# Performance work log

Measured on AMD Instinct MI355X. Metric: run time of the kernel, lower is better.

The kernel has to match this reference:

```python
import math
import jax, jax.numpy as jnp
from jax import lax

D_MODEL = 1024
BATCH = 8
SEQ = 8192
DEPTH = 1
DEC_BATCH = 8
DEC_SEQ = 2048

D_SSM = D_MODEL // 2
SSM_GROUP = 16
N_SSM_GROUPS = D_SSM // SSM_GROUP
SSM_STATE = 64
D_HYENA = D_MODEL - D_SSM
HYENA_ORDER = 2
HYENA_SHORT = 3
HYENA_BANDS = 8
HYENA_POS_DIM = 1 + 2 * HYENA_BANDS
HYENA_FILTER_HIDDEN = 64
HYENA_TIME_SCALE = 4096.0
HYENA_MAX_PERIOD = 10000.0
N_FILTERS = HYENA_ORDER * 2 * D_HYENA
D_IN = D_SSM + (HYENA_ORDER + 1) * D_HYENA
D_FF = 128 * math.ceil(8 * D_MODEL / 3 / 128)
LN_EPS = 1e-5
RMS_EPS = 1e-6
FILTER_EPS = 1e-6
DEEPNORM_ALPHA = (2.0 * DEPTH) ** 0.25
DEEPNORM_BETA = (8.0 * DEPTH) ** -0.25


F32 = jnp.float32


def _layer_norm(x, g, b):
    xf = x.astype(F32)
    mu = jnp.mean(xf, axis=-1, keepdims=True)
    xc = xf - mu
    var = jnp.mean(xc * xc, axis=-1, keepdims=True)
    return (xc * lax.rsqrt(var + LN_EPS) * g.astype(F32) + b.astype(F32)).astype(x.dtype)


def _rms_norm(x, g, dtype):
    xf = x.astype(F32)
    ms = jnp.mean(xf * xf, axis=-1, keepdims=True)
    return (xf * lax.rsqrt(ms + RMS_EPS) * g.astype(F32)).astype(dtype)


def _swiglu(x, w_gate, w_up, w_down):
    return (jax.nn.silu(x @ w_gate) * (x @ w_up)) @ w_down


def _ffn_sublayer(x, w_gate, w_up, w_down, ln_g, ln_b):
    return _layer_norm(DEEPNORM_ALPHA * x + 0.5 * _swiglu(x, w_gate, w_up, w_down), ln_g, ln_b)


def _short_conv(x, w, b):
    L = x.shape[1]
    pad = HYENA_SHORT // 2
    xp = jnp.pad(x, ((0, 0), (pad, pad), (0, 0)))
    y = b
    for j in range(HYENA_SHORT):
        y = y + xp[:, j:j + L] * w[j]
    return y


def _complex_linear_combine(e1, e2):
    a1r, a1i, b1r, b1i = e1
    a2r, a2i, b2r, b2i = e2
    ar = a2r * a1r - a2i * a1i
    ai = a2r * a1i + a2i * a1r
    br = a2r * b1r - a2i * b1i + b2r
    bi = a2r * b1i + a2i * b1r + b2i
    return ar, ai, br, bi


def _s5_discretize(lam_re, lam_im, log_step, b_re, b_im):
    step = jnp.exp(log_step)[:, None]
    mag = jnp.exp(lam_re * step)
    ar = mag * jnp.cos(lam_im * step)
    ai = mag * jnp.sin(lam_im * step)
    nr = ar - 1.0
    ni = ai
    den = lam_re * lam_re + lam_im * lam_im
    qr = (nr * lam_re + ni * lam_im) / den
    qi = (ni * lam_re - nr * lam_im) / den
    bbr = qr[..., None] * b_re - qi[..., None] * b_im
    bbi = qr[..., None] * b_im + qi[..., None] * b_re
    return ar, ai, bbr, bbi


def _s5_scan(u, ar, ai, bbr, bbi, c_re, c_im, reverse):
    L = u.shape[0]
    bur = jnp.einsum('lgh,gph->lgp', u, bbr)
    bui = jnp.einsum('lgh,gph->lgp', u, bbi)
    a_r = jnp.broadcast_to(ar, (L,) + ar.shape)
    a_i = jnp.broadcast_to(ai, (L,) + ai.shape)
    _, _, hr, hi = lax.associative_scan(_complex_linear_combine, (a_r, a_i, bur, bui),
                                        reverse=reverse, axis=0)
    return jnp.einsum('lgp,ghp->lgh', hr, c_re) - jnp.einsum('lgp,ghp->lgh', hi, c_im)


def _s5_mixer(u, lam_re, lam_im, log_step, b_re, b_im, c_re, c_im, d):
    nb, L, _ = u.shape
    ug = u.astype(F32).reshape(nb, L, N_SSM_GROUPS, SSM_GROUP)
    lam_re, lam_im, log_step = lam_re.astype(F32), lam_im.astype(F32), log_step.astype(F32)
    b_re, b_im, c_re, c_im = b_re.astype(F32), b_im.astype(F32), c_re.astype(F32), c_im.astype(F32)
    d = d.astype(F32)
    fwd = _s5_discretize(lam_re[0], lam_im[0], log_step[0], b_re[0], b_im[0])
    bwd = _s5_discretize(lam_re[1], lam_im[1], log_step[1], b_re[1], b_im[1])

    def one_sequence(us):
        yf = _s5_scan(us, *fwd, c_re[0], c_im[0], False)
        yb = _s5_scan(us, *bwd, c_re[1], c_im[1], True)
        return yf + yb + d * us

    y = lax.map(one_sequence, ug)
    return y.reshape(nb, L, D_SSM)


def _hyena_filter_spectrum(L, w1, b1, w2, b2, w3, sin_freq, log_decay):
    w1, b1, w2, b2, w3 = (a.astype(F32) for a in (w1, b1, w2, b2, w3))
    sin_freq, log_decay = sin_freq.astype(F32), log_decay.astype(F32)
    t = jnp.arange(L, dtype=F32)
    t_lin = t / HYENA_TIME_SCALE
    omega = jnp.exp(-math.log(HYENA_MAX_PERIOD) * jnp.arange(HYENA_BANDS, dtype=F32) / HYENA_BANDS)
    ang = t[:, None] * omega[None, :]
    feats = jnp.concatenate([t_lin[:, None], jnp.sin(ang), jnp.cos(ang)], axis=-1)
    hdn = jnp.sin(sin_freq[0] * (feats @ w1 + b1))
    hdn = jnp.sin(sin_freq[1] * (hdn @ w2 + b2))
    filt = (hdn @ w3) * jnp.exp(-t_lin[:, None] * jnp.exp(log_decay)[None, :])
    filt = filt.reshape(L, HYENA_ORDER, 2, D_HYENA)
    fwd = filt[:, :, 0]
    bwd = filt[:, :, 1]
    k = jnp.concatenate([fwd, jnp.zeros((1, HYENA_ORDER, D_HYENA), F32), bwd[:0:-1]], axis=0)
    k = k / (jnp.sum(jnp.abs(k), axis=0, keepdims=True) + FILTER_EPS)
    return jnp.fft.rfft(k, axis=0)


def _hyena_mixer(v, gates, k_f, bias):
    L = v.shape[1]
    n = 2 * L
    z = v
    for o in range(HYENA_ORDER):
        zf = jnp.fft.rfft(z, n=n, axis=1)
        y = jnp.fft.irfft(zf * k_f[None, :, o], n=n, axis=1)[:, :L]
        z = gates[o] * (y + bias[o] * z)
    return z


def _mixing_sublayer(h, w_in,
                     ssm_lam_re, ssm_lam_im, ssm_log_step, ssm_b_re, ssm_b_im, ssm_c_re, ssm_c_im,
                     ssm_d, ssm_glu_w, ssm_glu_b, ssm_norm_g,
                     hy_short_w, hy_short_b, hy_filt_w1, hy_filt_b1, hy_filt_w2, hy_filt_b2,
                     hy_filt_w3, hy_sin_freq, hy_log_decay, hy_bias, hy_norm_g, w_out):
    proj = h @ w_in
    u = proj[..., :D_SSM]
    hy = _short_conv(proj[..., D_SSM:], hy_short_w, hy_short_b).astype(F32)
    v = hy[..., :D_HYENA]
    gates = [hy[..., D_HYENA * (o + 1):D_HYENA * (o + 2)] for o in range(HYENA_ORDER)]

    y_ssm = _s5_mixer(u, ssm_lam_re, ssm_lam_im, ssm_log_step, ssm_b_re, ssm_b_im,
                      ssm_c_re, ssm_c_im, ssm_d)
    g = jax.nn.gelu(y_ssm)
    y_ssm = g * jax.nn.sigmoid(g @ ssm_glu_w.astype(F32) + ssm_glu_b.astype(F32))

    k_f = _hyena_filter_spectrum(h.shape[1], hy_filt_w1, hy_filt_b1, hy_filt_w2, hy_filt_b2,
                                 hy_filt_w3, hy_sin_freq, hy_log_decay)
    y_hy = _hyena_mixer(v, gates, k_f, hy_bias.astype(F32))

    mixed = jnp.concatenate([_rms_norm(y_ssm, ssm_norm_g, h.dtype),
                             _rms_norm(y_hy, hy_norm_g, h.dtype)], axis=-1)
    return mixed @ w_out


def _run_trunk(x, ffn1_w_gate, ffn1_w_up, ffn1_w_down, ln1_g, ln1_b, w_in,
               ssm_lam_re, ssm_lam_im, ssm_log_step, ssm_b_re, ssm_b_im, ssm_c_re, ssm_c_im,
               ssm_d, ssm_glu_w, ssm_glu_b, ssm_norm_g,
               hy_short_w, hy_short_b, hy_filt_w1, hy_filt_b1, hy_filt_w2, hy_filt_b2, hy_filt_w3,
               hy_sin_freq, hy_log_decay, hy_bias, hy_norm_g, w_out, ln2_g, ln2_b,
               ffn2_w_gate, ffn2_w_up, ffn2_w_down, ln3_g, ln3_b):
    for l in range(DEPTH):
        x = _ffn_sublayer(x, ffn1_w_gate[l], ffn1_w_up[l], ffn1_w_down[l], ln1_g[l], ln1_b[l])
        mix = _mixing_sublayer(x, w_in[l],
                               ssm_lam_re[l], ssm_lam_im[l], ssm_log_step[l], ssm_b_re[l], ssm_b_im[l],
                               ssm_c_re[l], ssm_c_im[l], ssm_d[l], ssm_glu_w[l], ssm_glu_b[l], ssm_norm_g[l],
                               hy_short_w[l], hy_short_b[l], hy_filt_w1[l], hy_filt_b1[l], hy_filt_w2[l],
                               hy_filt_b2[l], hy_filt_w3[l], hy_sin_freq[l], hy_log_decay[l], hy_bias[l],
                               hy_norm_g[l], w_out[l])
        x = _layer_norm(DEEPNORM_ALPHA * x + mix, ln2_g[l], ln2_b[l])
        x = _ffn_sublayer(x, ffn2_w_gate[l], ffn2_w_up[l], ffn2_w_down[l], ln3_g[l], ln3_b[l])
    return x


def setup_inputs(seed: int = 0) -> dict:
    key = jax.random.key(seed)
    ks = iter(jax.random.split(key, 48))
    nrm = lambda shape, scale: scale * jax.random.normal(next(ks), shape, F32)
    G, H, P = N_SSM_GROUPS, SSM_GROUP, SSM_STATE
    Dp = DEPTH

    x_prompt = jax.random.normal(next(ks), (BATCH, SEQ, D_MODEL), F32)
    x_sample = jax.random.normal(next(ks), (DEC_BATCH, DEC_SEQ, D_MODEL), F32)

    ffn1_w_gate = nrm((Dp, D_MODEL, D_FF), D_MODEL ** -0.5)
    ffn1_w_up = nrm((Dp, D_MODEL, D_FF), D_MODEL ** -0.5)
    ffn1_w_down = nrm((Dp, D_FF, D_MODEL), DEEPNORM_BETA * D_FF ** -0.5)
    ln1_g = 1.0 + nrm((Dp, D_MODEL), 0.02)
    ln1_b = nrm((Dp, D_MODEL), 0.02)

    w_in = nrm((Dp, D_MODEL, D_IN), D_MODEL ** -0.5)

    ssm_lam_re = -0.5 + nrm((Dp, 2, G, P), 0.01)
    ssm_lam_im = jnp.pi * jnp.arange(P, dtype=F32) + nrm((Dp, 2, G, P), 0.01)
    ssm_log_step = jax.random.uniform(next(ks), (Dp, 2, G), F32, math.log(1e-3), math.log(1e-1))
    ssm_b_re = nrm((Dp, 2, G, P, H), (2.0 * H) ** -0.5)
    ssm_b_im = nrm((Dp, 2, G, P, H), (2.0 * H) ** -0.5)
    ssm_c_re = nrm((Dp, 2, G, H, P), (2.0 * P) ** -0.5)
    ssm_c_im = nrm((Dp, 2, G, H, P), (2.0 * P) ** -0.5)
    ssm_d = nrm((Dp, G, H), 1.0)
    ssm_glu_w = nrm((Dp, D_SSM, D_SSM), D_SSM ** -0.5)
    ssm_glu_b = nrm((Dp, D_SSM), 0.02)
    ssm_norm_g = 1.0 + nrm((Dp, D_SSM), 0.02)

    hy_short_w = nrm((Dp, HYENA_SHORT, (HYENA_ORDER + 1) * D_HYENA), HYENA_SHORT ** -0.5)
    hy_short_b = nrm((Dp, (HYENA_ORDER + 1) * D_HYENA), 0.02)
# ... rest of the reference not shown
```

## Files before the change

### kernel.hip

```cpp
#include <hip/hip_runtime.h>
#include <hip/hip_cooperative_groups.h>
#include <cstdio>
#include <cstdint>
namespace cg = cooperative_groups;

#define LAS __attribute__((address_space(3)))
typedef unsigned short bf16_t;
typedef short bf16x8 __attribute__((ext_vector_type(8)));
typedef float f32x4 __attribute__((ext_vector_type(4)));
typedef float f32x2 __attribute__((ext_vector_type(2)));
typedef float f32x16 __attribute__((ext_vector_type(16)));
typedef unsigned u32x4 __attribute__((ext_vector_type(4)));
typedef unsigned u32x2 __attribute__((ext_vector_type(2)));
struct __attribute__((packed, aligned(4))) U4A4 { unsigned x, y, z, w; };

constexpr int MP = 65536, MS = 16384, MT = 81920, DM = 1024, FF = 2816, DIN = 2048;
constexpr int LP = 8192, LS = 2048;
constexpr int NCHUNK = MT / 16;
constexpr float ALPHA = 1.189207115002721f;
constexpr float LN_EPS = 1e-5f, RMS_EPS = 1e-6f, FILTER_EPS = 1e-6f;
constexpr int NTHREADS = 512, NWAVES = 8;
constexpr int LDS_BYTES = 147456;

constexpr size_t MiB = 1u << 20;
constexpr size_t WS_WGU1 = 0 * MiB, WS_WD1 = 12 * MiB, WS_WIN = 18 * MiB, WS_WGLU = 22 * MiB, WS_WOUT = 23 * MiB, WS_WGU2 = 25 * MiB, WS_WD2 = 36 * MiB;
constexpr size_t WS_WEND = 42 * MiB, WS_WMAT = 46 * MiB, WS_SCAN = 54 * MiB, WS_PART = 55 * MiB  ;
constexpr size_t WS_XB = 58 * MiB;
constexpr size_t WS_H = 218 * MiB;
constexpr size_t WS_YHY = 658 * MiB;
constexpr size_t WS_FRAW = 738 * MiB;
constexpr size_t WS_FP = 802 * MiB;
constexpr size_t WS_FS = 868 * MiB;
constexpr size_t WS_END = 886 * MiB;

__device__ __forceinline__ unsigned f2bf(float f) { unsigned u = __builtin_bit_cast(unsigned, f); return (u + 0x7fffu + ((u >> 16) & 1u)) >> 16; }
__device__ __forceinline__ unsigned pk2(float lo, float hi) { return f2bf(lo) | (f2bf(hi) << 16); }
__device__ __forceinline__ float bf_lo(unsigned u) { return __builtin_bit_cast(float, u << 16); }
__device__ __forceinline__ float bf_hi(unsigned u) { return __builtin_bit_cast(float, u & 0xffff0000u); }
__device__ __forceinline__ float bf2f(bf16_t h) { return __builtin_bit_cast(float, (unsigned)h << 16); }
__device__ __forceinline__ float wave_sum(float v) {
#pragma unroll
    for (int o = 1; o < 64; o <<= 1) v += __shfl_xor(v, o);
    return v;
}
#define LDS_WAIT() asm volatile("s_waitcnt lgkmcnt(0)" ::: "memory")

namespace pg8 {
constexpr int BM = 256, BK = 64, HALF = 128, HTB = HALF * BK * 2, NXCD = 8, WGM = 8;
__device__ __forceinline__ int lds_byte(int r, int c) { const int st = (r >> 4) * 2 + (c >> 5), rr = r & 15, cc = c & 31, ob = rr * 64 + cc * 2; return st * 1024 + (ob ^ (((ob >> 9) & 1) << 5)); }
__device__ __forceinline__ void stage_rc(int b, int& R, int& C) { const int st = b / 1024, sb = b % 1024, swz = sb ^ (((sb >> 9) & 1) << 5); R = (st >> 1) * 16 + swz / 64; C = (st & 1) * 32 + (swz % 64) / 2; }
__device__ __forceinline__ int perm32(int rho) { const int n = rho >> 4, i = rho & 15; return 8 * (i >> 2) + 4 * n + (i & 3); }
struct Unit { int pm, pn; };
struct Gemm { const bf16_t* A; const bf16_t* Bt; int K, lda, ldb; };
struct StaticOrder {
    int nM, nN, nwg, G, c;
    __device__ void init(int M, int N, int G_, int c_) { nM = M / BM; nN = N / BM; nwg = nM * nN; G = G_; c = c_; }
    __device__ bool next(int i, Unit& u) const {
        const long L = (long)i * G + c; if (L >= nwg) return false;
        int wgid = (int)L; { const int q = nwg / NXCD, r = nwg % NXCD, xcd = wgid % NXCD, off = wgid / NXCD; wgid = (xcd < r ? xcd * (q + 1) : r * (q + 1) + (xcd - r) * q) + off; }
        const int nig = WGM * nN, gid = wgid / nig, fm = gid * WGM, gsz = (nM - fm) < WGM ? (nM - fm) : WGM;
        u.pm = fm + ((wgid % nig) % gsz); u.pn = (wgid % nig) / gsz; return true;
    }
};
struct GroupOrder {
    int G, c;
    __device__ bool next(int i, Unit& u) const { const int L = i * G + c; if (L >= 640) return false; u.pm = L; u.pn = L / 20; return true; }
};

template <class Epi, class Sched, bool ALIGN_EPI>
// ... 57 lines not shown
            PG8_LDA(At, 1, 1); PG8_STAGE(PG8_SB(1, 0), b3, voffB); PG8_STAGE(PG8_SB(1, 1), b3 + hstepB, voffB); PG8_STAGE(PG8_SA(1, 0), a3, voffA);
            PG8_WAIT_V(8); PG8_WAIT_L(0); PG8_BAR; PG8_MMA(1, 0, At, B0); PG8_MMA(1, 1, At, B1); PG8_BAR; PG8_SCHED;
        }
        if constexpr (ALIGN_EPI) { if (wr == 0) PG8_BAR; }
        { int l2 = threadIdx.x; asm volatile("" : "+v"(l2)); E(acc, cur, wr, wc, l2 & 15, (l2 >> 4) & 3); }
        if (!has_next) break;
#pragma unroll
        for (int a = 0; a < 2; ++a)
#pragma unroll
            for (int b = 0; b < 2; ++b)
#pragma unroll
                for (int m = 0; m < 4; ++m)
#pragma unroll
                    for (int n = 0; n < 2; ++n) acc[a][b][m][n] = (f32x4){0.f, 0.f, 0.f, 0.f};
        cur = nxt; cA = nA; cB = nB; ++ui;
        if constexpr (ALIGN_EPI) { if (wr == 1) PG8_BAR; }
    }
    PG8_WAIT_V(0);
    if constexpr (!ALIGN_EPI) { if (wr == 0) PG8_BAR; }
    PG8_BAR;
#undef PG8_SA
#undef PG8_SB
#undef PG8_STAGE
#undef PG8_LDA
#undef PG8_LDB
#undef PG8_MMA
#undef PG8_WAIT_V
#undef PG8_WAIT_L
#undef PG8_BAR
#undef PG8_SCHED
}

typedef f32x4 Acc[2][2][4][2];
__device__ __forceinline__ float sigmoidf(float x) { return 1.f / (1.f + __expf(-x)); }
__device__ __forceinline__ float gelu_tanh(float x) { const float z = 0.7978845608028654f * (x + 0.044715f * x * x * x); return x * sigmoidf(2.f * z); }
__device__ __forceinline__ u32x4 pack8(const f32x4 a, const f32x4 b) { u32x4 w; w.x = pk2(a[0], a[1]); w.y = pk2(a[2], a[3]); w.z = pk2(b[0], b[1]); w.w = pk2(b[2], b[3]); return w; }

template <class T> __device__ __forceinline__ T* gp(const void* base, unsigned byteoff) { return (T*)((char*)base + byteoff); }
struct EpiSwiGLU {
    bf16_t* H;
    __device__ __forceinline__ void operator()(const Acc& acc, const Unit& u, int wr, int wc, int fr, int fq) const {
        const int row0 = u.pm * BM + wr * 64 + fr, hid = u.pn * 128 + wc * 32 + 8 * fq;
        const unsigned off0 = (unsigned)(row0 * FF + hid) * 2u;
#pragma unroll
        for (int ai = 0; ai < 2; ++ai)
#pragma unroll
            for (int m = 0; m < 4; ++m) {
                f32x4 o[2];
#pragma unroll
                for (int n = 0; n < 2; ++n)
#pragma unroll
                    for (int j = 0; j < 4; ++j) { const float gt = acc[ai][0][m][n][j], up = acc[ai][1][m][n][j]; o[n][j] = gt * sigmoidf(gt) * up; }
                *gp<u32x4>(H, off0 + (unsigned)((ai * HALF + m * 16) * FF) * 2u) = pack8(o[0], o[1]);
            }
    }
};
struct EpiResid {
    const float* x0; const float* x1; float* out; float s;
    __device__ __forceinline__ void operator()(const Acc& acc, const Unit& u, int wr, int wc, int fr, int fq) const {
        const int row0 = u.pm * BM + wr * 64 + fr, col0 = u.pn * BM + wc * 32 + 8 * fq;
        const bool lo = u.pm * BM < MP;
        const float* xb = lo ? x0 : x1;
        const unsigned xoff0 = (unsigned)((lo ? row0 : row0 - MP) * DM + col0) * 4u, ooff0 = (unsigned)(row0 * DM + col0) * 4u;
#pragma unroll
        for (int ai = 0; ai < 2; ++ai)
#pragma unroll
            for (int m = 0; m < 4; ++m) {
// ... 3 lines not shown
                    const f32x4 a = *gp<const f32x4>(xb, xoff0 + d + bj * HALF * 4), b = *gp<const f32x4>(xb, xoff0 + d + bj * HALF * 4 + 16);
                    *gp<f32x4>(out, ooff0 + d + bj * HALF * 4) = a * ALPHA + acc[ai][bj][m][0] * s;
                    *gp<f32x4>(out, ooff0 + d + bj * HALF * 4 + 16) = b * ALPHA + acc[ai][bj][m][1] * s;
                }
            }
    }
};
struct EpiWin {
    bf16_t* UEXT; bf16_t* PHY;
    __device__ __forceinline__ void operator()(const Acc& acc, const Unit& u, int wr, int wc, int fr, int fq) const {
        const int row0 = u.pm * BM + wr * 64 + fr, col0 = u.pn * BM + wc * 32 + 8 * fq;
        if (u.pn < 2) {
#pragma unroll
            for (int ai = 0; ai < 2; ++ai)
#pragma unroll
                for (int m = 0; m < 4; ++m) {
                    const int row = row0 + ai * HALF + m * 16, chunk = row >> 4, tl = row & 15;
#pragma unroll
                    for (int bj = 0; bj < 2; ++bj) { const int c0 = col0 + bj * HALF, g = c0 >> 4, h0 = c0 & 15;
                        *gp<u32x4>(UEXT, (unsigned)((g * NCHUNK + chunk) * 512 + tl * 16 + h0) * 2u) = pack8(acc[ai][bj][m][0], acc[ai][bj][m][1]); }
                }
        } else {
            const unsigned off0 = (unsigned)((col0 - 512) * MT + row0) * 2u;
#pragma unroll
            for (int bj = 0; bj < 2; ++bj)
#pragma unroll
                for (int n = 0; n < 2; ++n)
#pragma unroll
                    for (int j = 0; j < 4; ++j) {
                        const unsigned co = off0 + (unsigned)((bj * HALF + 4 * n + j) * MT) * 2u;
#pragma unroll
                        for (int ai = 0; ai < 2; ++ai)
#pragma unroll
                            for (int m = 0; m < 4; ++m) *gp<bf16_t>(PHY, co + (unsigned)(ai * HALF + m * 16) * 2u) = (bf16_t)f2bf(acc[ai][bj][m][n][j]);
                    }
        }
    }
};
struct EpiS {
    float* S;
    __device__ __forceinline__ void operator()(const Acc& acc, const Unit& u, int wr, int wc, int fr, int fq) const {
        const int row0 = u.pm * BM + wr * 64 + fr, col0 = wc * 32 + 8 * fq;
        const unsigned off0 = (unsigned)(row0 * 256 + col0) * 4u;
#pragma unroll
        for (int ai = 0; ai < 2; ++ai)
#pragma unroll
            for (int m = 0; m < 4; ++m) { const unsigned d = off0 + (unsigned)((ai * HALF + m * 16) * 256) * 4u;
#pragma unroll
                for (int bj = 0; bj < 2; ++bj) { *gp<f32x4>(S, d + bj * HALF * 4) = acc[ai][bj][m][0]; *gp<f32x4>(S, d + bj * HALF * 4 + 16) = acc[ai][bj][m][1]; } }
    }
};
struct EpiY {
    bf16_t* G;
    __device__ __forceinline__ void operator()(const Acc& acc, const Unit& u, int wr, int wc, int fr, int fq) const {
        const int g = u.pn, row0 = u.pm * BM + wr * 64 + fr - g * NCHUNK, col0 = wc * 32 + 8 * fq;
#pragma unroll
        for (int ai = 0; ai < 2; ++ai)
#pragma unroll
            for (int m = 0; m < 4; ++m) { const int chunk = row0 + ai * HALF + m * 16;
#pragma unroll
                for (int bj = 0; bj < 2; ++bj) { const int col = col0 + bj * HALF, t = col >> 4, h0 = col & 15;
                    f32x4 o[2];
#pragma unroll
                    for (int n = 0; n < 2; ++n)
#pragma unroll
                        for (int j = 0; j < 4; ++j) o[n][j] = gelu_tanh(acc[ai][bj][m][n][j]);
                    *gp<u32x4>(G, (unsigned)((chunk * 16 + t) * 512 + g * 16 + h0) * 2u) = pack8(o[0], o[1]); } }
    }
};
struct EpiGLU {
    const bf16_t* G; const float* bias; bf16_t* Y;
    __device__ __forceinline__ void operator()(const Acc& acc, const Unit& u, int wr, int wc, int fr, int fq) const {
        const int row0 = u.pm * BM + wr * 64 + fr, col0 = u.pn * BM + wc * 32 + 8 * fq;
#pragma unroll
        for (int bj = 0; bj < 2; ++bj) { const int col = col0 + bj * HALF;
            const f32x4 b0 = *(const f32x4*)(bias + col), b1 = *(const f32x4*)(bias + col + 4);
#pragma unroll
            for (int ai = 0; ai < 2; ++ai)
#pragma unroll
                for (int m = 0; m < 4; ++m) { const unsigned off = (unsigned)((row0 + ai * HALF + m * 16) * 512 + col) * 2u;
                    const u32x4 gv = *gp<const u32x4>(G, off);
                    const float gg[8] = {bf_lo(gv.x), bf_hi(gv.x), bf_lo(gv.y), bf_hi(gv.y), bf_lo(gv.z), bf_hi(gv.z), bf_lo(gv.w), bf_hi(gv.w)};
                    f32x4 o[2];
#pragma unroll
                    for (int j = 0; j < 4; ++j) { o[0][j] = gg[j] * sigmoidf(acc[ai][bj][m][0][j] + b0[j]); o[1][j] = gg[4 + j] * sigmoidf(acc[ai][bj][m][1][j] + b1[j]); }
                    *gp<u32x4>(Y, off) = pack8(o[0], o[1]); } }
    }
};
}

struct Params { const float* in[38]; float* out; unsigned char* ws; };
enum { I_XP = 0, I_XS, I_G1, I_U1, I_D1, I_LN1G, I_LN1B, I_WIN, I_LRE, I_LIM, I_LSTEP, I_BRE, I_BIM, I_CRE, I_CIM, I_SD, I_GLUW, I_GLUB, I_SNG,
       I_HSW, I_HSB, I_FW1, I_FB1, I_FW2, I_FB2, I_FW3, I_SFREQ, I_LDEC, I_HBIAS, I_HNG, I_WOUT, I_LN2G, I_LN2B, I_G2, I_U2, I_D2, I_LN3G, I_LN3B };

__device__ __forceinline__ void transpose_item(const float* W, int K, int N, bf16_t* WT, int k0, int n0, int dst_row0, LAS float* scr, int lane) {
#pragma unroll 8
    for (int i = 0; i < 32; ++i) { const int kk = 2 * i + (lane >> 5); scr[kk * 33 + (lane & 31)] = W[(size_t)(k0 + kk) * N + n0 + (lane & 31)]; }
    LDS_WAIT();
    const int c = lane & 7;
#pragma unroll
    for (int j = 0; j < 4; ++j) { const int n = (lane >> 3) + 8 * j; const LAS float* s = scr + (8 * c) * 33 + n;
        u32x4 o; o.x = pk2(s[0 * 33], s[1 * 33]); o.y = pk2(s[2 * 33], s[3 * 33]); o.z = pk2(s[4 * 33], s[5 * 33]); o.w = pk2(s[6 * 33], s[7 * 33]);
        *(u32x4*)(WT + (size_t)(dst_row0 + n) * K + k0 + 8 * c) = o; }
    LDS_WAIT();
}

__device__ __forceinline__ void transpose_job(const Params& P, int it, LAS float* scr, int lane) {
    unsigned char* ws = P.ws;
    const float* W; bf16_t* WT; int K, N, mode = 0;
    constexpr int I_GU = 16 * 88, I_D = 44 * 32, I_IN = 16 * 64, I_GL = 8 * 16, I_O = 16 * 32;
    int r = it;
    if (r < I_GU) { W = P.in[I_G1]; WT = (bf16_t*)(ws + WS_WGU1); K = DM; N = FF; mode = 1; }
    else if ((r -= I_GU) < I_GU) { W = P.in[I_U1]; WT = (bf16_t*)(ws + WS_WGU1); K = DM; N = FF; mode = 2; }
    else if ((r -= I_GU) < I_D) { W = P.in[I_D1]; WT = (bf16_t*)(ws + WS_WD1); K = FF; N = DM; }
    else if ((r -= I_D) < I_IN) { W = P.in[I_WIN]; WT = (bf16_t*)(ws + WS_WIN); K = DM; N = DIN; }
    else if ((r -= I_IN) < I_GL) { W = P.in[I_GLUW]; WT = (bf16_t*)(ws + WS_WGLU); K = 512; N = 512; }
    else if ((r -= I_GL) < I_O) { W = P.in[I_WOUT]; WT = (bf16_t*)(ws + WS_WOUT); K = DM; N = DM; }
    else if ((r -= I_O) < I_GU) { W = P.in[I_G2]; WT = (bf16_t*)(ws + WS_WGU2); K = DM; N = FF; mode = 1; }
    else if ((r -= I_GU) < I_GU) { W = P.in[I_U2]; WT = (bf16_t*)(ws + WS_WGU2); K = DM; N = FF; mode = 2; }
    else { r -= I_GU; W = P.in[I_D2]; WT = (bf16_t*)(ws + WS_WD2); K = FF; N = DM; }
    const int nblk = N / 32, kb = r / nblk, nb = r % nblk, k0 = 64 * kb, n0 = 32 * nb;
    const int dst = mode ? (256 * (n0 >> 7) + (n0 & 127) + (mode == 2 ? 128 : 0)) : n0;
// ... 122 lines not shown
    bf16_t* F = (bf16_t*)(P.ws + (ty ? WS_FS : WS_FP));
    for (int tt0 = tch * 512; tt0 < tch * 512 + 512; tt0 += 64) {
#pragma unroll 8
        for (int i = 0; i < 32; ++i) { const int tl = 2 * i + half; scr[tl * 33 + cc] = FRAW[(size_t)(tt0 + tl) * 2048 + n] * inv; }
        LDS_WAIT();
        const int t = tt0 + lane; const int idx = dir ? C0 + t : C0 - t; const bool wr = !(dir && t == 0);
        for (int c2 = 0; c2 < 32; ++c2) { const bf16_t v = (bf16_t)f2bf(scr[lane * 33 + c2]); bf16_t* dst = F + (size_t)(o * 512 + ctile * 32 + c2) * (2 * RLEN);
            if (wr) { dst[idx] = v; dst[RLEN + idx - 1] = v; } }
        LDS_WAIT();
    }
}
constexpr int N_FNORM_ITEMS = 1024 + 256;

__device__ __forceinline__ void ln_rows(float* X, bf16_t* XB, const float* gam, const float* bet, int gw, int ngw, int lane, bool wb) {
    f32x4 gv[4], bv[4];
#pragma unroll
    for (int j = 0; j < 4; ++j) { gv[j] = *(const f32x4*)(gam + 4 * lane + 256 * j); bv[j] = *(const f32x4*)(bet + 4 * lane + 256 * j); }
    for (int m = gw; m < MT; m += ngw) {
        float* xr = X + (size_t)m * DM + 4 * lane; f32x4 v[4]; float s = 0.f;
#pragma unroll
        for (int j = 0; j < 4; ++j) { v[j] = *(const f32x4*)(xr + 256 * j); s += (v[j][0] + v[j][1]) + (v[j][2] + v[j][3]); }
        const float mean = wave_sum(s) * (1.f / DM); float s2 = 0.f;
#pragma unroll
        for (int j = 0; j < 4; ++j) { v[j] = v[j] - mean; s2 += (v[j][0] * v[j][0] + v[j][1] * v[j][1]) + (v[j][2] * v[j][2] + v[j][3] * v[j][3]); }
        const float rstd = 1.f / sqrtf(wave_sum(s2) * (1.f / DM) + LN_EPS);
#pragma unroll
        for (int j = 0; j < 4; ++j) { const f32x4 o = v[j] * rstd * gv[j] + bv[j]; *(f32x4*)(xr + 256 * j) = o;
            if (wb) { u32x2 w; w.x = pk2(o[0], o[1]); w.y = pk2(o[2], o[3]); *(u32x2*)(XB + (size_t)m * DM + 4 * lane + 256 * j) = w; } }
    }
}

constexpr int ZERO_OFF = 131072;
#ifndef RING
#define RING 2
#endif
__device__ __forceinline__ bf16x8 ld_filt(const bf16_t* p) { const U4A4 v = *(const U4A4*)p; u32x4 w; w.x = v.x; w.y = v.y; w.z = v.z; w.w = v.w; return __builtin_bit_cast(bf16x8, w); }

template <int NB>
__device__ __forceinline__ void hyena_unit(LAS unsigned char* lds, const Params& P, int c, int ty) {
    constexpr int L = NB * 32, NT = NB / 32, RLEN = 2 * L + 64, C0 = L + 32, BPW = NB / 8;
    int tid_ = threadIdx.x; asm volatile("" : "+v"(tid_));
    const int tid = tid_, wave = __builtin_amdgcn_readfirstlane(tid >> 6), lane = tid & 63, n = lane & 31, hh = lane >> 5;
    const int tb = ty ? MP : 0;
    const bf16_t* PHY = (const bf16_t*)(P.ws + WS_H + 160 * MiB);
    bf16_t* YHY = (bf16_t*)(P.ws + WS_YHY);
    const bf16_t* FILT = (const bf16_t*)(P.ws + (ty ? WS_FS : WS_FP));
    const float* sw = P.in[I_HSW]; const float* sb = P.in[I_HSB];
    {
        const bf16_t* pv = PHY + (size_t)c * MT + tb;
        const float w0 = sw[c], w1 = sw[1536 + c], w2 = sw[3072 + c], bb = sb[c];
        if (tid == 0) *(LAS u32x4*)(lds + ZERO_OFF) = (u32x4){0u, 0u, 0u, 0u};
        for (int ci = tid; ci < L; ci += NTHREADS) {
            const int b = ci / (L / 8), t0 = (ci % (L / 8)) * 8;
            const bf16_t* p = pv + (size_t)b * L + t0;
            const u32x4 raw = *(const u32x4*)p;
            float x[10];
            x[0] = t0 > 0 ? bf2f(p[-1]) : 0.f; x[9] = (t0 + 8 < L) ? bf2f(p[8]) : 0.f;
            x[1] = bf_lo(raw.x); x[2] = bf_hi(raw.x); x[3] = bf_lo(raw.y); x[4] = bf_hi(raw.y); x[5] = bf_lo(raw.z); x[6] = bf_hi(raw.z); x[7] = bf_lo(raw.w); x[8] = bf_hi(raw.w);
            float v[8];
#pragma unroll
            for (int e = 0; e < 8; ++e) v[e] = bb + w0 * x[e] + w1 * x[e + 1] + w2 * x[e + 2];
            u32x4 o; o.x = pk2(v[0], v[1]); o.y = pk2(v[2], v[3]); o.z = pk2(v[4], v[5]); o.w = pk2(v[6], v[7]);
            const int row = (t0 >> 5) * 8 + b, chunk = (t0 & 31) >> 3;
            *(LAS u32x4*)(lds + row * 64 + ((chunk ^ ((row >> 2) & 3)) << 4)) = o;
        }
    }
    __syncthreads();
    const int i_lo = wave * BPW;
#pragma unroll 1
    for (int o = 0; o < 2; ++o) {
        const bf16_t* R0 = FILT + (size_t)(o * 512 + c) * (2 * RLEN);
        const int par = n & 1;
        const bf16_t* Rl = R0 + par * (RLEN - 1) + (C0 - n + 8 * hh);
        f32x16 acc[NT];
#pragma unroll
        for (int T = 0; T < NT; ++T)
#pragma unroll
            for (int e = 0; e < 16; ++e) acc[T][e] = 0.f;
        const int d0 = i_lo - (NB - 1); constexpr int nd = NB + BPW - 1;
        const int swE = (n >> 2) & 3, swO = ((n >> 2) + 2) & 3;
        const int offE0 = n * 64 + ((hh ^ swE) << 4), offE1 = n * 64 + (((2 + hh) ^ swE) << 4);
        const int offO0 = n * 64 + ((hh ^ swO) << 4), offO1 = n * 64 + (((2 + hh) ^ swO) << 4);
        bf16x8 A[RING][2];
#pragma unroll
        for (int u = 0; u < RING; ++u) { A[u][0] = ld_filt(Rl - 32 * (d0 + u)); A[u][1] = ld_filt(Rl - 32 * (d0 + u) + 16); }
#pragma unroll 1
        for (int dd = 0; dd < nd; dd += RING) {
#pragma unroll
            for (int u = 0; u < RING; ++u) {
                const int d = d0 + dd + u;
                if (dd + u < nd) {
                    const int jb = i_lo - d;
                    const int o0 = (jb & 1) ? offO0 : offE0, o1 = (jb & 1) ? offO1 : offE1;
                    const int base0 = jb * 512 + o0, base1 = jb * 512 + o1;
#pragma unroll
                    for (int T = 0; T < NT; ++T) {
                        const int j0 = jb + 4 * T;
                        if (j0 > -4 && j0 < NB) {
                            const int row = j0 * 8 + n; const bool valid = (unsigned)row < (unsigned)(NB * 8);
                            const int a0 = valid ? base0 + T * 2048 : ZERO_OFF, a1 = valid ? base1 + T * 2048 : ZERO_OFF;
                            const bf16x8 b0 = *(const LAS bf16x8*)(lds + a0), b1 = *(const LAS bf16x8*)(lds + a1);
                            acc[T] = __builtin_amdgcn_mfma_f32_32x32x16_bf16(A[u][0], b0, acc[T], 0, 0, 0);
                            acc[T] = __builtin_amdgcn_mfma_f32_32x32x16_bf16(A[u][1], b1, acc[T], 0, 0, 0);
                        }
                    }
                }
                if (dd + u + RING < nd) { A[u][0] = ld_filt(Rl - 32 * (d + RING)); A[u][1] = ld_filt(Rl - 32 * (d + RING) + 16); }
            }
        }
        __syncthreads();
        {
            const int gch = 512 * (o + 1) + c;
            const bf16_t* pg = PHY + (size_t)gch * MT + tb;
            const float w0 = sw[gch], w1 = sw[1536 + gch], w2 = sw[3072 + gch], bb = sb[gch];
            const float hb = P.in[I_HBIAS][o * 512 + c];
            const int b = n & 7;
#pragma unroll
            for (int T = 0; T < NT; ++T) {
                const int ib = i_lo + 4 * T + (n >> 3), row = ib * 8 + b;
#pragma unroll
                for (int rg = 0; rg < 4; ++rg) {
                    const int t = 32 * ib + 8 * rg + 4 * hh;
                    const bf16_t* p = pg + (size_t)b * L + t;
                    const u32x2 raw = *(const u32x2*)p;
                    const float xm = t > 0 ? bf2f(p[-1]) : 0.f, xp = (t + 4 < L) ? bf2f(p[4]) : 0.f;
                    const float x1 = bf_lo(raw.x), x2 = bf_hi(raw.x), x3 = bf_lo(raw.y), x4 = bf_hi(raw.y);
                    const float g0 = bb + w0 * xm + w1 * x1 + w2 * x2, g1 = bb + w0 * x1 + w1 * x2 + w2 * x3, g2 = bb + w0 * x2 + w1 * x3 + w2 * x4, g3 = bb + w0 * x3 + w1 * x4 + w2 * xp;
                    const int za = row * 64 + ((rg ^ ((row >> 2) & 3)) << 4) + 8 * hh;
                    const u32x2 zr = *(const LAS u32x2*)(lds + za);
                    const float z0 = g0 * (acc[T][4 * rg + 0] + hb * bf_lo(zr.x)), z1 = g1 * (acc[T][4 * rg + 1] + hb * bf_hi(zr.x)),
                                z2 = g2 * (acc[T][4 * rg + 2] + hb * bf_lo(zr.y)), z3 = g3 * (acc[T][4 * rg + 3] + hb * bf_hi(zr.y));
                    u32x2 w; w.x = pk2(z0, z1); w.y = pk2(z2, z3);
                    if (o == 0) *(LAS u32x2*)(lds + za) = w;
                    else *(u32x2*)(YHY + (size_t)c * MT + tb + (size_t)b * L + t) = w;
                }
                __builtin_amdgcn_sched_barrier(0);
            }
        }
        __syncthreads();
    }
}

#ifndef PHMASK
#define PHMASK 0xFFFFFF
#endif
#define PH(k) if constexpr ((PHMASK >> (k)) & 1)
#define FRESH() int tid_ = threadIdx.x; asm volatile("" : "+v"(tid_)); const int tid = tid_, lane = tid & 63, wave = __builtin_amdgcn_readfirstlane(tid >> 6); \
    const int gw = bx * NWAVES + wave; unsigned char* ws = P.ws; asm volatile("" : "+s"(ws)); (void)lane; (void)gw; (void)tid
__global__ void __launch_bounds__(NTHREADS, 2) mega_fwd(Params P) {
    extern __shared__ __attribute__((aligned(16))) unsigned char lds_raw[];
    LAS unsigned char* lds = (LAS unsigned char*)lds_raw;
    cg::grid_group grid = cg::this_grid();
    const int G = gridDim.x, bx = blockIdx.x, NGW = G * NWAVES;

    PH(16) { FRESH(); for (int it = bx; it < 256; it += G) filt_raw_item((LAS float*)lds, P, it, tid); }
    PH(17) { FRESH(); for (int g = bx; g < 32; g += G) s5_mats((LAS float*)lds, P, g, tid); }
    PH(0) { FRESH();
        LAS float* scr = (LAS float*)(lds + wave * 16384);
        for (int it = gw; it < N_TRANSPOSE_ITEMS; it += NGW) transpose_job(P, it, scr, lane);
        bf16_t* XB = (bf16_t*)(ws + WS_XB);
        for (int m = gw; m < MT; m += NGW) {
            const float* xr = (m < MP ? P.in[I_XP] + (size_t)m * DM : P.in[I_XS] + (size_t)(m - MP) * DM) + 4 * lane;
#pragma unroll
            for (int j = 0; j < 4; ++j) { const f32x4 v = *(const f32x4*)(xr + 256 * j); u32x2 w; w.x = pk2(v[0], v[1]); w.y = pk2(v[2], v[3]); *(u32x2*)(XB + (size_t)m * DM + 4 * lane + 256 * j) = w; }
        }
    }
    grid.sync();
    PH(1) { FRESH(); pg8::Gemm g{(bf16_t*)(ws + WS_XB), (const bf16_t*)(ws + WS_WGU1), DM, DM, DM}; pg8::StaticOrder So; So.init(MT, 2 * FF, G, bx); pg8::EpiSwiGLU E{(bf16_t*)(ws + WS_H)};
      pg8::gemm_phase<pg8::EpiSwiGLU, pg8::StaticOrder, true>(lds, g, So, E); }
    grid.sync();
    PH(2) { FRESH(); pg8::Gemm g{(bf16_t*)(ws + WS_H), (const bf16_t*)(ws + WS_WD1), FF, FF, FF}; pg8::StaticOrder So; So.init(MT, DM, G, bx); pg8::EpiResid E{P.in[I_XP], P.in[I_XS], P.out, 0.5f};
      pg8::gemm_phase<pg8::EpiResid, pg8::StaticOrder, true>(lds, g, So, E); }
    grid.sync();
    PH(3) { FRESH(); ln_rows(P.out, (bf16_t*)(ws + WS_XB), P.in[I_LN1G], P.in[I_LN1B], gw, NGW, lane, true); }
    PH(18) { FRESH(); LAS float* scr = (LAS float*)(lds + wave * 16384);
      for (int it = gw; it < N_FNORM_ITEMS; it += NGW) filt_norm_item(P, it, scr, lane); }
    grid.sync();
    PH(4) { FRESH(); pg8::Gemm g{(bf16_t*)(ws + WS_XB), (const bf16_t*)(ws + WS_WIN), DM, DM, DM}; pg8::StaticOrder So; So.init(MT, DIN, G, bx); pg8::EpiWin E{(bf16_t*)(ws + WS_H), (bf16_t*)(ws + WS_H + 160 * MiB)};
      pg8::gemm_phase<pg8::EpiWin, pg8::StaticOrder, true>(lds, g, So, E); }
// ... 27 lines not shown
    PH(8) { FRESH(); pg8::Gemm g{(bf16_t*)(ws + WS_XB), (const bf16_t*)(ws + WS_WGLU), 512, 512, 512}; pg8::StaticOrder So; So.init(MT, 512, G, bx); pg8::EpiGLU E{(bf16_t*)(ws + WS_XB), P.in[I_GLUB], (bf16_t*)(ws + WS_XB + 80 * MiB)};
      pg8::gemm_phase<pg8::EpiGLU, pg8::StaticOrder, true>(lds, g, So, E); }
    PH(9) {
#pragma unroll 1
        for (int u = bx; u < 512; u += G) hyena_unit<256>(lds, P, u, 0);
#pragma unroll 1
        for (int u = bx; u < 512; u += G) hyena_unit<64>(lds, P, u, 1);
    }
    grid.sync();
    PH(10) { FRESH();
        const float* sng = P.in[I_SNG]; const float* hng = P.in[I_HNG];
        const bf16_t* YHY = (const bf16_t*)(ws + WS_YHY); const bf16_t* YSSM = (const bf16_t*)(ws + WS_XB + 80 * MiB); bf16_t* MIXED = (bf16_t*)(ws + WS_H);
        LAS unsigned* tile = (LAS unsigned*)lds;
        for (int tl = bx; tl < MT / 64; tl += G) {
            const int tok0 = tl * 64;
            for (int ci = tid; ci < 512 * 8; ci += NTHREADS) { const int c = ci >> 3, q = ci & 7; const u32x4 v = *(const u32x4*)(YHY + (size_t)c * MT + tok0 + q * 8);
                tile[c * 33 + q * 4 + 0] = v.x; tile[c * 33 + q * 4 + 1] = v.y; tile[c * 33 + q * 4 + 2] = v.z; tile[c * 33 + q * 4 + 3] = v.w; }
            for (int r = 0; r < 8; ++r) { const int tok = tok0 + wave * 8 + r;
                const u32x4 v = *(const u32x4*)(YSSM + (size_t)tok * 512 + 8 * lane);
                float x[8] = {bf_lo(v.x), bf_hi(v.x), bf_lo(v.y), bf_hi(v.y), bf_lo(v.z), bf_hi(v.z), bf_lo(v.w), bf_hi(v.w)}; float ss = 0.f;
#pragma unroll
                for (int e = 0; e < 8; ++e) ss += x[e] * x[e];
                const float sc = 1.f / sqrtf(wave_sum(ss) * (1.f / 512.f) + RMS_EPS);
                const f32x4 g0 = *(const f32x4*)(sng + 8 * lane), g1 = *(const f32x4*)(sng + 8 * lane + 4);
                u32x4 w; w.x = pk2(x[0] * sc * g0[0], x[1] * sc * g0[1]); w.y = pk2(x[2] * sc * g0[2], x[3] * sc * g0[3]); w.z = pk2(x[4] * sc * g1[0], x[5] * sc * g1[1]); w.w = pk2(x[6] * sc * g1[2], x[7] * sc * g1[3]);
                *(u32x4*)(MIXED + (size_t)tok * DM + 8 * lane) = w; }
            __syncthreads();
            for (int r = 0; r < 4; ++r) { const int tp = wave * 4 + r; float xa[8], xb[8], sa = 0.f, sb2 = 0.f;
#pragma unroll
                for (int k = 0; k < 8; ++k) { const unsigned v = tile[(lane + 64 * k) * 33 + tp]; xa[k] = bf_lo(v); xb[k] = bf_hi(v); sa += xa[k] * xa[k]; sb2 += xb[k] * xb[k]; }
                const float sca = 1.f / sqrtf(wave_sum(sa) * (1.f / 512.f) + RMS_EPS), scb = 1.f / sqrtf(wave_sum(sb2) * (1.f / 512.f) + RMS_EPS);
                bf16_t* oa = MIXED + (size_t)(tok0 + 2 * tp) * DM + 512; bf16_t* ob = oa + DM;
#pragma unroll
                for (int k = 0; k < 8; ++k) { const float gg = hng[lane + 64 * k]; oa[lane + 64 * k] = (bf16_t)f2bf(xa[k] * sca * gg); ob[lane + 64 * k] = (bf16_t)f2bf(xb[k] * scb * gg); } }
            __syncthreads();
        }
    }
    grid.sync();
    PH(11) { FRESH(); pg8::Gemm g{(bf16_t*)(ws + WS_H), (const bf16_t*)(ws + WS_WOUT), DM, DM, DM}; pg8::StaticOrder So; So.init(MT, DM, G, bx); pg8::EpiResid E{P.out, P.out + (size_t)MP * DM, P.out, 1.0f};
      pg8::gemm_phase<pg8::EpiResid, pg8::StaticOrder, true>(lds, g, So, E); }
    grid.sync();
    PH(12) { FRESH(); ln_rows(P.out, (bf16_t*)(ws + WS_XB), P.in[I_LN2G], P.in[I_LN2B], gw, NGW, lane, true); }
    grid.sync();
    PH(13) { FRESH(); pg8::Gemm g{(bf16_t*)(ws + WS_XB), (const bf16_t*)(ws + WS_WGU2), DM, DM, DM}; pg8::StaticOrder So; So.init(MT, 2 * FF, G, bx); pg8::EpiSwiGLU E{(bf16_t*)(ws + WS_H)};
      pg8::gemm_phase<pg8::EpiSwiGLU, pg8::StaticOrder, true>(lds, g, So, E); }
    grid.sync();
    PH(14) { FRESH(); pg8::Gemm g{(bf16_t*)(ws + WS_H), (const bf16_t*)(ws + WS_WD2), FF, FF, FF}; pg8::StaticOrder So; So.init(MT, DM, G, bx); pg8::EpiResid E{P.out, P.out + (size_t)MP * DM, P.out, 0.5f};
      pg8::gemm_phase<pg8::EpiResid, pg8::StaticOrder, true>(lds, g, So, E); }
    grid.sync();
    PH(15) { FRESH(); ln_rows(P.out, (bf16_t*)(ws + WS_XB), P.in[I_LN3G], P.in[I_LN3B], gw, NGW, lane, false); }
}

extern "C" void kernel_launch(void* const* d_in, const int* in_sizes, int n_in, void* d_out, int out_size, void* d_ws, size_t ws_size, hipStream_t stream) {
    static int grid = 0;
    if (grid == 0) {
        if (n_in != 38 || out_size != MT * DM || ws_size < WS_END) { fprintf(stderr, "kernel_launch: unexpected problem: n_in %d out %d ws %zu (need %zu)\n", n_in, out_size, ws_size, (size_t)WS_END); grid = -1; return; }
        int dev = 0, cus = 0, per_cu = 0;
        hipGetDevice(&dev);
        hipDeviceGetAttribute(&cus, hipDeviceAttributeMultiprocessorCount, dev);
        hipFuncSetAttribute((const void*)mega_fwd, hipFuncAttributeMaxDynamicSharedMemorySize, LDS_BYTES);
        hipOccupancyMaxActiveBlocksPerMultiprocessor(&per_cu, (const void*)mega_fwd, NTHREADS, LDS_BYTES);
        if (per_cu < 1) { fprintf(stderr, "kernel_launch: occupancy query says %d blocks per CU\n", per_cu); per_cu = 1; }
        (void)hipGetLastError();
        grid = cus * per_cu;
        fprintf(stderr, "kernel_launch: grid %d (cus %d x %d)\n", grid, cus, per_cu);
    }
    if (grid < 0) return;
// ... 8 lines not shown
```

Measured before the change: 6.465 ms.

## Pipeline Hyena long-conv MFMA loop, use hardware bf16 pack and fast sigmoid

The Hyena long-convolution unit is restructured into edge and steady-state loops. The steady-state loop double-buffers LDS B-operand reads in batches and keeps a deeper filter-load ring of 4. Explicit zero padding in LDS replaces the per-iteration validity select, and the gate-loads of the epilogue are prefetched one tile ahead. Separately, the bf16 packing now uses the v_cvt_pk_bf16_f32 instruction and sigmoid uses raw exp2/rcp intrinsics. A REPMASK phase-repeat debug knob is also added, and the extra registers from the deeper ring and buffers may lower occupancy.

```diff
diff --git a/kernel.hip b/kernel.hip
--- a/kernel.hip
+++ b/kernel.hip
@@ -34,7 +34,7 @@
 constexpr size_t WS_END = 886 * MiB;
 
 __device__ __forceinline__ unsigned f2bf(float f) { unsigned u = __builtin_bit_cast(unsigned, f); return (u + 0x7fffu + ((u >> 16) & 1u)) >> 16; }
-__device__ __forceinline__ unsigned pk2(float lo, float hi) { return f2bf(lo) | (f2bf(hi) << 16); }
+__device__ __forceinline__ unsigned pk2(float lo, float hi) { unsigned r; asm("v_cvt_pk_bf16_f32 %0, %1, %2" : "=v"(r) : "v"(lo), "v"(hi)); return r; }
 __device__ __forceinline__ float bf_lo(unsigned u) { return __builtin_bit_cast(float, u << 16); }
 __device__ __forceinline__ float bf_hi(unsigned u) { return __builtin_bit_cast(float, u & 0xffff0000u); }
 __device__ __forceinline__ float bf2f(bf16_t h) { return __builtin_bit_cast(float, (unsigned)h << 16); }
@@ -158,7 +158,7 @@
 }
 
 typedef f32x4 Acc[2][2][4][2];
-__device__ __forceinline__ float sigmoidf(float x) { return 1.f / (1.f + __expf(-x)); }
+__device__ __forceinline__ float sigmoidf(float x) { return __builtin_amdgcn_rcpf(1.f + __builtin_amdgcn_exp2f(-1.4426950408889634f * x)); }
 __device__ __forceinline__ float gelu_tanh(float x) { const float z = 0.7978845608028654f * (x + 0.044715f * x * x * x); return x * sigmoidf(2.f * z); }
 __device__ __forceinline__ u32x4 pack8(const f32x4 a, const f32x4 b) { u32x4 w; w.x = pk2(a[0], a[1]); w.y = pk2(a[2], a[3]); w.z = pk2(b[0], b[1]); w.w = pk2(b[2], b[3]); return w; }
 
@@ -228,7 +228,8 @@
 #pragma unroll
                         for (int ai = 0; ai < 2; ++ai)
 #pragma unroll
-                            for (int m = 0; m < 4; ++m) *gp<bf16_t>(PHY, co + (unsigned)(ai * HALF + m * 16) * 2u) = (bf16_t)f2bf(acc[ai][bj][m][n][j]);
+                            for (int m = 0; m < 4; m += 2) { const unsigned pr = pk2(acc[ai][bj][m][n][j], acc[ai][bj][m + 1][n][j]);
+                                *gp<bf16_t>(PHY, co + (unsigned)(ai * HALF + m * 16) * 2u) = (bf16_t)(pr & 0xffffu); *gp<bf16_t>(PHY, co + (unsigned)(ai * HALF + m * 16 + 16) * 2u) = (bf16_t)(pr >> 16); }
                     }
         }
     }
@@ -284,6 +285,7 @@
     }
 };
 }
+using pg8::gp;
 
 struct Params { const float* in[38]; float* out; unsigned char* ws; };
 enum { I_XP = 0, I_XS, I_G1, I_U1, I_D1, I_LN1G, I_LN1B, I_WIN, I_LRE, I_LIM, I_LSTEP, I_BRE, I_BIM, I_CRE, I_CIM, I_SD, I_GLUW, I_GLUB, I_SNG,
@@ -472,13 +474,15 @@
 
 constexpr int ZERO_OFF = 131072;
 #ifndef RING
-#define RING 2
+#define RING 4
 #endif
-__device__ __forceinline__ bf16x8 ld_filt(const bf16_t* p) { const U4A4 v = *(const U4A4*)p; u32x4 w; w.x = v.x; w.y = v.y; w.z = v.z; w.w = v.w; return __builtin_bit_cast(bf16x8, w); }
-
+__device__ __forceinline__ u32x4 ld_filt(const bf16_t* p) { const U4A4 v = *(const U4A4*)p; u32x4 w; w.x = v.x; w.y = v.y; w.z = v.z; w.w = v.w; return w; }
+
+constexpr int ZB = 4096;
 template <int NB>
 __device__ __forceinline__ void hyena_unit(LAS unsigned char* lds, const Params& P, int c, int ty) {
-    constexpr int L = NB * 32, NT = NB / 32, RLEN = 2 * L + 64, C0 = L + 32, BPW = NB / 8;
+    constexpr int L = NB * 32, NT = NB / 32, RLEN = 2 * L + 64, C0 = L + 32, BPW = NB / 8, ZBYTES = NB * 8 * 64;
+    constexpr int HB = 2;
     int tid_ = threadIdx.x; asm volatile("" : "+v"(tid_));
     const int tid = tid_, wave = __builtin_amdgcn_readfirstlane(tid >> 6), lane = tid & 63, n = lane & 31, hh = lane >> 5;
     const int tb = ty ? MP : 0;
@@ -486,10 +490,13 @@
     bf16_t* YHY = (bf16_t*)(P.ws + WS_YHY);
     const bf16_t* FILT = (const bf16_t*)(P.ws + (ty ? WS_FS : WS_FP));
     const float* sw = P.in[I_HSW]; const float* sb = P.in[I_HSB];
+    LAS unsigned char* Z = lds + ZB;
     {
         const bf16_t* pv = PHY + (size_t)c * MT + tb;
         const float w0 = sw[c], w1 = sw[1536 + c], w2 = sw[3072 + c], bb = sb[c];
-        if (tid == 0) *(LAS u32x4*)(lds + ZERO_OFF) = (u32x4){0u, 0u, 0u, 0u};
+        if (tid < 224) *(LAS u32x4*)(lds + ZB - 3584 + tid * 16) = (u32x4){0u, 0u, 0u, 0u};
+        else if (tid < 448) *(LAS u32x4*)(lds + ZB + ZBYTES + (tid - 224) * 16) = (u32x4){0u, 0u, 0u, 0u};
+#pragma unroll 4
         for (int ci = tid; ci < L; ci += NTHREADS) {
             const int b = ci / (L / 8), t0 = (ci % (L / 8)) * 8;
             const bf16_t* p = pv + (size_t)b * L + t0;
@@ -502,80 +509,104 @@
             for (int e = 0; e < 8; ++e) v[e] = bb + w0 * x[e] + w1 * x[e + 1] + w2 * x[e + 2];
             u32x4 o; o.x = pk2(v[0], v[1]); o.y = pk2(v[2], v[3]); o.z = pk2(v[4], v[5]); o.w = pk2(v[6], v[7]);
             const int row = (t0 >> 5) * 8 + b, chunk = (t0 & 31) >> 3;
-            *(LAS u32x4*)(lds + row * 64 + ((chunk ^ ((row >> 2) & 3)) << 4)) = o;
+            *(LAS u32x4*)(Z + row * 64 + ((chunk ^ ((row >> 2) & 3)) << 4)) = o;
         }
     }
     __syncthreads();
     const int i_lo = wave * BPW;
+    const int swE = (n >> 2) & 3, swO = ((n >> 2) + 2) & 3;
+    const int offE0 = n * 64 + ((hh ^ swE) << 4), offE1 = n * 64 + (((2 + hh) ^ swE) << 4);
+    const int offO0 = n * 64 + ((hh ^ swO) << 4), offO1 = n * 64 + (((2 + hh) ^ swO) << 4);
 #pragma unroll 1
     for (int o = 0; o < 2; ++o) {
         const bf16_t* R0 = FILT + (size_t)(o * 512 + c) * (2 * RLEN);
-        const int par = n & 1;
-        const bf16_t* Rl = R0 + par * (RLEN - 1) + (C0 - n + 8 * hh);
+        const int rl = ((n & 1) * (RLEN - 1) + (C0 - n + 8 * hh)) * 2;
         f32x16 acc[NT];
 #pragma unroll
         for (int T = 0; T < NT; ++T)
 #pragma unroll
             for (int e = 0; e < 16; ++e) acc[T][e] = 0.f;
         const int d0 = i_lo - (NB - 1); constexpr int nd = NB + BPW - 1;
-        const int swE = (n >> 2) & 3, swO = ((n >> 2) + 2) & 3;
-        const int offE0 = n * 64 + ((hh ^ swE) << 4), offE1 = n * 64 + (((2 + hh) ^ swE) << 4);
-        const int offO0 = n * 64 + ((hh ^ swO) << 4), offO1 = n * 64 + (((2 + hh) ^ swO) << 4);
-        bf16x8 A[RING][2];
-#pragma unroll
-        for (int u = 0; u < RING; ++u) { A[u][0] = ld_filt(Rl - 32 * (d0 + u)); A[u][1] = ld_filt(Rl - 32 * (d0 + u) + 16); }
+        u32x4 ring[RING][2];
+#pragma unroll
+        for (int u = 0; u < RING; ++u) { ring[u][0] = ld_filt(gp<const bf16_t>(R0, (unsigned)(rl - 64 * (d0 + u)))); ring[u][1] = ld_filt(gp<const bf16_t>(R0, (unsigned)(rl - 64 * (d0 + u) + 32))); }
+#define HY_ROTATE(dd) const bf16x8 A0 = __builtin_bit_cast(bf16x8, ring[0][0]), A1 = __builtin_bit_cast(bf16x8, ring[0][1]); _Pragma("unroll") for (int u = 0; u + 1 < RING; ++u) { ring[u][0] = ring[u + 1][0]; ring[u][1] = ring[u + 1][1]; } \
+        if ((dd) + RING < nd) { ring[RING - 1][0] = ld_filt(gp<const bf16_t>(R0, (unsigned)(rl - 64 * (d0 + (dd) + RING)))); ring[RING - 1][1] = ld_filt(gp<const bf16_t>(R0, (unsigned)(rl - 64 * (d0 + (dd) + RING) + 32))); }
+#define HY_EDGE(dd) { HY_ROTATE(dd) const int jb = i_lo - (d0 + (dd)); const int base0 = jb * 512 + ((jb & 1) ? offO0 : offE0), base1 = jb * 512 + ((jb & 1) ? offO1 : offE1); \
+        _Pragma("unroll") for (int bi = 0; bi < NT / HB; ++bi) { const int j0 = jb + 4 * HB * bi; if (j0 > -4 * HB && j0 < NB) { bf16x8 be[2 * HB]; \
+            _Pragma("unroll") for (int q = 0; q < HB; ++q) { be[2 * q] = *(const LAS bf16x8*)(Z + base0 + (bi * HB + q) * 2048); be[2 * q + 1] = *(const LAS bf16x8*)(Z + base1 + (bi * HB + q) * 2048); } \
+            _Pragma("unroll") for (int q = 0; q < HB; ++q) acc[bi * HB + q] = __builtin_amdgcn_mfma_f32_32x32x16_bf16(A0, be[2 * q], acc[bi * HB + q], 0, 0, 0); \
+            _Pragma("unroll") for (int q = 0; q < HB; ++q) acc[bi * HB + q] = __builtin_amdgcn_mfma_f32_32x32x16_bf16(A1, be[2 * q + 1], acc[bi * HB + q], 0, 0, 0); } } }
 #pragma unroll 1
-        for (int dd = 0; dd < nd; dd += RING) {
-#pragma unroll
-            for (int u = 0; u < RING; ++u) {
-                const int d = d0 + dd + u;
-                if (dd + u < nd) {
-                    const int jb = i_lo - d;
-                    const int o0 = (jb & 1) ? offO0 : offE0, o1 = (jb & 1) ? offO1 : offE1;
-                    const int base0 = jb * 512 + o0, base1 = jb * 512 + o1;
-#pragma unroll
-                    for (int T = 0; T < NT; ++T) {
-                        const int j0 = jb + 4 * T;
-                        if (j0 > -4 && j0 < NB) {
-                            const int row = j0 * 8 + n; const bool valid = (unsigned)row < (unsigned)(NB * 8);
-                            const int a0 = valid ? base0 + T * 2048 : ZERO_OFF, a1 = valid ? base1 + T * 2048 : ZERO_OFF;
-                            const bf16x8 b0 = *(const LAS bf16x8*)(lds + a0), b1 = *(const LAS bf16x8*)(lds + a1);
-                            acc[T] = __builtin_amdgcn_mfma_f32_32x32x16_bf16(A[u][0], b0, acc[T], 0, 0, 0);
-                            acc[T] = __builtin_amdgcn_mfma_f32_32x32x16_bf16(A[u][1], b1, acc[T], 0, 0, 0);
-                        }
-                    }
+        for (int dd = 0; dd < BPW - 1; ++dd) HY_EDGE(dd)
+        {
+            constexpr int NBATCH = NT / HB;
+            bf16x8 Bq[2][2 * HB];
+#define HY_BASES(jb_) const int base0 = (jb_) * 512 + (((jb_) & 1) ? offO0 : offE0), base1 = (jb_) * 512 + (((jb_) & 1) ? offO1 : offE1)
+#define HY_READ(buf, bi) _Pragma("unroll") for (int q = 0; q < HB; ++q) { Bq[buf][2 * q] = *(const LAS bf16x8*)(Z + base0 + ((bi) * HB + q) * 2048); Bq[buf][2 * q + 1] = *(const LAS bf16x8*)(Z + base1 + ((bi) * HB + q) * 2048); }
+            { HY_BASES(i_lo - (d0 + BPW - 1)); HY_READ(0, 0) }
+#pragma unroll 1
+            for (int dd = BPW - 1; dd < NB; ++dd) {
+                HY_ROTATE(dd)
+                const int jb = i_lo - (d0 + dd);
+#pragma unroll
+                for (int bi = 0; bi < NBATCH; ++bi) {
+                    if (bi + 1 < NBATCH) { HY_BASES(jb); HY_READ((bi + 1) & 1, bi + 1) }
+                    else if (dd + 1 < NB) { HY_BASES(jb - 1); HY_READ((bi + 1) & 1, 0) }
+#pragma unroll
+                    for (int q = 0; q < HB; ++q) acc[bi * HB + q] = __builtin_amdgcn_mfma_f32_32x32x16_bf16(A0, Bq[bi & 1][2 * q], acc[bi * HB + q], 0, 0, 0);
+#pragma unroll
+                    for (int q = 0; q < HB; ++q) acc[bi * HB + q] = __builtin_amdgcn_mfma_f32_32x32x16_bf16(A1, Bq[bi & 1][2 * q + 1], acc[bi * HB + q], 0, 0, 0);
                 }
-                if (dd + u + RING < nd) { A[u][0] = ld_filt(Rl - 32 * (d + RING)); A[u][1] = ld_filt(Rl - 32 * (d + RING) + 16); }
+                if constexpr (NBATCH & 1) {
+#pragma unroll
+                    for (int q = 0; q < 2 * HB; ++q) Bq[0][q] = Bq[1][q];
+                }
             }
-        }
+#undef HY_READ
+#undef HY_BASES
+        }
+#pragma unroll 1
+        for (int dd = NB; dd < nd; ++dd) HY_EDGE(dd)
+#undef HY_EDGE
+#undef HY_ROTATE
         __syncthreads();
         {
+            int l3 = threadIdx.x; asm volatile("" : "+v"(l3));
+            const int n3 = l3 & 31, h3 = (l3 >> 5) & 1;
             const int gch = 512 * (o + 1) + c;
             const bf16_t* pg = PHY + (size_t)gch * MT + tb;
+            bf16_t* py = YHY + (size_t)c * MT + tb;
             const float w0 = sw[gch], w1 = sw[1536 + gch], w2 = sw[3072 + gch], bb = sb[gch];
             const float hb = P.in[I_HBIAS][o * 512 + c];
-            const int b = n & 7;
+            const int b = n3 & 7;
+            u32x2 graw[2][4]; float gxm[2][4], gxp[2][4];
+#define HY_GLOAD(buf, T_) { const int ib_ = i_lo + 4 * (T_) + (n3 >> 3); _Pragma("unroll") for (int rg = 0; rg < 4; ++rg) { const int t = 32 * ib_ + 8 * rg + 4 * h3; const unsigned go = (unsigned)(b * L + t) * 2u; \
+                graw[buf][rg] = *gp<const u32x2>(pg, go); gxm[buf][rg] = t > 0 ? bf2f(*gp<const bf16_t>(pg, go - 2u)) : 0.f; gxp[buf][rg] = (t + 4 < L) ? bf2f(*gp<const bf16_t>(pg, go + 8u)) : 0.f; } }
+            HY_GLOAD(0, 0)
 #pragma unroll
             for (int T = 0; T < NT; ++T) {
-                const int ib = i_lo + 4 * T + (n >> 3), row = ib * 8 + b;
+                const int ib = i_lo + 4 * T + (n3 >> 3), row = ib * 8 + b;
+                if (T + 1 < NT) HY_GLOAD((T + 1) & 1, T + 1)
 #pragma unroll
                 for (int rg = 0; rg < 4; ++rg) {
-                    const int t = 32 * ib + 8 * rg + 4 * hh;
-                    const bf16_t* p = pg + (size_t)b * L + t;
-                    const u32x2 raw = *(const u32x2*)p;
-                    const float xm = t > 0 ? bf2f(p[-1]) : 0.f, xp = (t + 4 < L) ? bf2f(p[4]) : 0.f;
+                    const int t = 32 * ib + 8 * rg + 4 * h3;
+                    const unsigned go = (unsigned)(b * L + t) * 2u;
+                    const u32x2 raw = graw[T & 1][rg];
+                    const float xm = gxm[T & 1][rg], xp = gxp[T & 1][rg];
                     const float x1 = bf_lo(raw.x), x2 = bf_hi(raw.x), x3 = bf_lo(raw.y), x4 = bf_hi(raw.y);
                     const float g0 = bb + w0 * xm + w1 * x1 + w2 * x2, g1 = bb + w0 * x1 + w1 * x2 + w2 * x3, g2 = bb + w0 * x2 + w1 * x3 + w2 * x4, g3 = bb + w0 * x3 + w1 * x4 + w2 * xp;
-                    const int za = row * 64 + ((rg ^ ((row >> 2) & 3)) << 4) + 8 * hh;
-                    const u32x2 zr = *(const LAS u32x2*)(lds + za);
+                    const int za = row * 64 + ((rg ^ ((row >> 2) & 3)) << 4) + 8 * h3;
+                    const u32x2 zr = *(const LAS u32x2*)(Z + za);
                     const float z0 = g0 * (acc[T][4 * rg + 0] + hb * bf_lo(zr.x)), z1 = g1 * (acc[T][4 * rg + 1] + hb * bf_hi(zr.x)),
                                 z2 = g2 * (acc[T][4 * rg + 2] + hb * bf_lo(zr.y)), z3 = g3 * (acc[T][4 * rg + 3] + hb * bf_hi(zr.y));
                     u32x2 w; w.x = pk2(z0, z1); w.y = pk2(z2, z3);
-                    if (o == 0) *(LAS u32x2*)(lds + za) = w;
-                    else *(u32x2*)(YHY + (size_t)c * MT + tb + (size_t)b * L + t) = w;
+                    if (o == 0) *(LAS u32x2*)(Z + za) = w;
+                    else *gp<u32x2>(py, go) = w;
                 }
                 __builtin_amdgcn_sched_barrier(0);
             }
+#undef HY_GLOAD
         }
         __syncthreads();
     }
@@ -584,7 +615,10 @@
 #ifndef PHMASK
 #define PHMASK 0xFFFFFF
 #endif
-#define PH(k) if constexpr ((PHMASK >> (k)) & 1)
+#ifndef REPMASK
+#define REPMASK 0
+#endif
+#define PH(k) for (int rep_ = 0; rep_ < 1 + ((REPMASK >> (k)) & 1); ++rep_) if constexpr ((PHMASK >> (k)) & 1)
 #define FRESH() int tid_ = threadIdx.x; asm volatile("" : "+v"(tid_)); const int tid = tid_, lane = tid & 63, wave = __builtin_amdgcn_readfirstlane(tid >> 6); \
     const int gw = bx * NWAVES + wave; unsigned char* ws = P.ws; asm volatile("" : "+s"(ws)); (void)lane; (void)gw; (void)tid
 __global__ void __launch_bounds__(NTHREADS, 2) mega_fwd(Params P) {
@@ -678,7 +712,7 @@
                 const float sca = 1.f / sqrtf(wave_sum(sa) * (1.f / 512.f) + RMS_EPS), scb = 1.f / sqrtf(wave_sum(sb2) * (1.f / 512.f) + RMS_EPS);
                 bf16_t* oa = MIXED + (size_t)(tok0 + 2 * tp) * DM + 512; bf16_t* ob = oa + DM;
 #pragma unroll
-                for (int k = 0; k < 8; ++k) { const float gg = hng[lane + 64 * k]; oa[lane + 64 * k] = (bf16_t)f2bf(xa[k] * sca * gg); ob[lane + 64 * k] = (bf16_t)f2bf(xb[k] * scb * gg); } }
+                for (int k = 0; k < 8; ++k) { const float gg = hng[lane + 64 * k]; const unsigned pr = pk2(xa[k] * sca * gg, xb[k] * scb * gg); oa[lane + 64 * k] = (bf16_t)(pr & 0xffffu); ob[lane + 64 * k] = (bf16_t)(pr >> 16); } }
             __syncthreads();
         }
     }
```

Result: faster. 5.826 ms (-9.9%).
